# Kernel tuning notes

Measured on AMD Instinct MI355X. Metric: run time of the kernel, lower is better.

## Reference

```python
import math
import jax, jax.numpy as jnp
from jax import lax

D_MODEL = 1024
BATCH = 16
SEQ = 2048
DEPTH = 4

GRID_W = 64
CTX_LEN = 256
N_MIXERS = 3
N_MOD = 9
D_FF = 2816
MACARON_W = 0.5
NORM_EPS = 1e-6
NEG_INF = -1e9

DA_HEADS = 8
DA_HEAD_DIM = 64
DA_Q_BLOCK = 128
ROPE_BASE = 10000.0
ROPE_PAIRS = DA_HEAD_DIM // 4

NA_HEADS = 16
NA_HEAD_DIM = D_MODEL // NA_HEADS
NA_ROWS = 8
NA_COLS = 16

RW_HEAD = 64
RW_HEADS = D_MODEL // RW_HEAD
RW_DECAY_LORA = 64
RW_AAA_LORA = 64
RW_GATE_LORA = 160
RW_LN_EPS = 64e-5


def _rmsnorm(h, g):
    hf = h.astype(jnp.float32)
    hf = hf * lax.rsqrt(jnp.mean(hf * hf, axis=-1, keepdims=True) + NORM_EPS)
    return hf.astype(h.dtype) * g


def _modulate(h, shift, scale):
    return h * (1 + scale) + shift


def _ffn_sublayer(h, mod, g_pre, g_post, w_in, w_out):
    shift, scale, gate = mod
    u = _modulate(_rmsnorm(h, g_pre), shift, scale)
    a, b = jnp.split(u @ w_in, 2, axis=-1)
    y = (jax.nn.silu(a) * b) @ w_out
    return h + MACARON_W * gate * _rmsnorm(y, g_post)


def _axial_rope_tables(seq_len):
    t = jnp.arange(seq_len)
    pos = jnp.stack([t // GRID_W, t % GRID_W], axis=-1).astype(jnp.float32)
    freq = ROPE_BASE ** (-jnp.arange(ROPE_PAIRS, dtype=jnp.float32) / ROPE_PAIRS)
    ang = pos[:, :, None] * freq
    return jnp.cos(ang), jnp.sin(ang)


def _axial_rope(x, cos, sin):
    d = x.shape[-1]
    xr = x.reshape(x.shape[:-1] + (2, 2, d // 4))
    x1, x2 = xr[..., 0, :], xr[..., 1, :]
    bshape = (cos.shape[0],) + (1,) * (x.ndim - 3) + (2, d // 4)
    c = cos.reshape(bshape).astype(x.dtype)
    s = sin.reshape(bshape).astype(x.dtype)
    return jnp.stack([x1 * c - x2 * s, x2 * c + x1 * s], axis=-2).reshape(x.shape)


def _attend(q, k, v):
    s = jnp.einsum('bthd,bkhd->bhtk', q, k).astype(jnp.float32)
    p = jax.nn.softmax(s, axis=-1).astype(v.dtype)
    return jnp.einsum('bhtk,bkhd->bthd', p, v)


def _diff_attend(q, k, v, lam):
    s = jnp.einsum('bthjd,bkhjd->bhjtk', q, k).astype(jnp.float32)
    p = jax.nn.softmax(s, axis=-1)
    p = p[:, :, 0] - lam.astype(jnp.float32) * p[:, :, 1]
    return jnp.einsum('bhtk,bkhe->bthe', p.astype(v.dtype), v)


def _diff_attention(uc, ux, w_in, w_out, lam_vec, subln_g, lam_init, cos, sin, need_ctx):
    B, S, D = ux.shape
    H, d = DA_HEADS, DA_HEAD_DIM

    def proj(u):
        L = u.shape[1]
        q, k, v = jnp.split(u @ w_in, 3, axis=-1)
        return (q.reshape(B, L, H, 2, d) * d ** -0.5, k.reshape(B, L, H, 2, d), v.reshape(B, L, H, 2 * d))

    qc, kc, vc = proj(uc)
    qx, kx, vx = proj(ux)
    qx = _axial_rope(qx, cos, sin)
    kx = _axial_rope(kx, cos, sin)
    lam = (jnp.exp(jnp.sum(lam_vec[0] * lam_vec[1])) - jnp.exp(jnp.sum(lam_vec[2] * lam_vec[3]))
           + lam_init)
    k_all = jnp.concatenate([kc, kx], axis=1)
    v_all = jnp.concatenate([vc, vx], axis=1)
    nb = S // DA_Q_BLOCK
    qb = jnp.moveaxis(qx.reshape(B, nb, DA_Q_BLOCK, H, 2, d), 1, 0)
    ox = lax.map(lambda q: _diff_attend(q, k_all, v_all, lam), qb)
    ox = jnp.moveaxis(ox, 0, 1).reshape(B, S, H, 2 * d)

    def out(o):
        o = _rmsnorm(o, subln_g) * (1 - lam_init)
        return o.reshape(o.shape[0], o.shape[1], H * 2 * d) @ w_out

    yx = out(ox)
    yc = out(_diff_attend(qc, kc, vc, lam)) if need_ctx else None
    return yc, yx


def _neighbourhood_attention(uc, ux, w_in, w_out, rpb, need_ctx):
    B, S, D = ux.shape
    C = uc.shape[1]
    H, d = NA_HEADS, NA_HEAD_DIM
    rows = S // GRID_W
    kr = min(NA_ROWS, rows)

    def proj(u):
        L = u.shape[1]
        q, k, v = jnp.split(u @ w_in, 3, axis=-1)
        return q.reshape(B, L, H, d) * d ** -0.5, k.reshape(B, L, H, d), v.reshape(B, L, H, d)

    qc, kc, vc = proj(uc)
    qx, kx, vx = proj(ux)
    q_grid = qx.reshape(B, rows, GRID_W, H, d)
    k_grid = kx.reshape(B, rows, GRID_W, H, d)
    v_grid = vx.reshape(B, rows, GRID_W, H, d)
    col = jnp.arange(GRID_W)
    col_start = jnp.clip(col - NA_COLS // 2, 0, GRID_W - NA_COLS)
    col_in = (col[None, :] >= col_start[:, None]) & (col[None, :] < col_start[:, None] + NA_COLS)
    col_off = jnp.clip(col[None, :] - col[:, None] + NA_COLS - 1, 0, 2 * NA_COLS - 2)
    col_bias = jnp.where(col_in, rpb[:, :, col_off].astype(jnp.float32), NEG_INF)

    def row_block(r):
        rs = jnp.clip(r - kr // 2, 0, rows - kr)
        q = lax.dynamic_index_in_dim(q_grid, r, axis=1, keepdims=False)
        kb = lax.dynamic_slice_in_dim(k_grid, rs, kr, axis=1)
        vb = lax.dynamic_slice_in_dim(v_grid, rs, kr, axis=1)
        bias = jnp.swapaxes(col_bias[:, rs + jnp.arange(kr) - r + NA_ROWS - 1], 1, 2)
        s_lat = jnp.einsum('bqhd,brkhd->bhqrk', q, kb).astype(jnp.float32) + bias
        s_ctx = jnp.einsum('bqhd,bchd->bhqc', q, kc).astype(jnp.float32)
        s = jnp.concatenate([s_ctx, s_lat.reshape(B, H, GRID_W, kr * GRID_W)], axis=-1)
        p = jax.nn.softmax(s, axis=-1).astype(vx.dtype)
        p_ctx = p[..., :C]
        p_lat = p[..., C:].reshape(B, H, GRID_W, kr, GRID_W)
        return (jnp.einsum('bhqc,bchd->bqhd', p_ctx, vc)
                + jnp.einsum('bhqrk,brkhd->bqhd', p_lat, vb))

    ox = lax.map(row_block, jnp.arange(rows))
    yx = jnp.moveaxis(ox, 0, 1).reshape(B, S, D) @ w_out
    yc = _attend(qc, kc, vc).reshape(B, C, D) @ w_out if need_ctx else None
    return yc, yx


def _rwkv7_prep(u, mu, w_in, w0, w1, w2, a0, a1, a2, g1, g2, k_k, k_a):
    B, L, D = u.shape
    H, N = RW_HEADS, RW_HEAD
    f32 = jnp.float32
    zero = jnp.zeros_like(u[:, :1])
    xx = 0.5 * (jnp.concatenate([zero, u[:, :-1]], axis=1) + jnp.concatenate([u[:, 1:], zero], axis=1)) - u
    xr, xw, xk, xv, xa, xg = [u + xx * mu[j] for j in range(6)]
    w_r, w_k, w_v = jnp.split(w_in, 3, axis=1)
    r = xr @ w_r
    k = xk @ w_k
    v = xv @ w_v
    lora_w = jnp.einsum('zblr,zrd->zbld', jnp.tanh(jnp.einsum('bld,zdr->zblr', xw, w1)), w2)
    w_log = -jax.nn.softplus(-(w0[:, None, None, :] + lora_w).astype(f32)) - 0.5
    decay = jnp.exp(-jnp.exp(w_log))
    a = jax.nn.sigmoid(a0[:, None, None, :]
                       + jnp.einsum('zblr,zrd->zbld', jnp.einsum('bld,zdr->zblr', xa, a1), a2))
    g = jax.nn.sigmoid(xg @ g1) @ g2
    kk = (k * k_k).reshape(B, L, H, N).astype(f32)
    kk = kk / jnp.maximum(jnp.linalg.norm(kk, axis=-1, keepdims=True), 1e-12)
    kd = k[None] * (1 + (a - 1) * k_a)

    def heads(t):
        return t.reshape(t.shape[:-1] + (H, N)).astype(f32)

    def two(t):
        return jnp.broadcast_to(t, (2,) + t.shape)

    def orient(t):
        t = jnp.stack([t[0], jnp.flip(t[1], axis=1)])
        return jnp.moveaxis(t, 2, 0)

    scan_in = (orient(two(heads(r))), orient(heads(decay)), orient(heads(kd)),
               orient(two(heads(v))), orient(two(-kk)), orient(kk[None] * heads(a)))
    return scan_in, (r, kd, v, g)


def _wkv7_scan(state0, r, w, k, v, a, b):
    def step(S, inp):
        rt, wt, kt, vt, at, bt = inp
        sa = jnp.einsum('zbhvk,zbhk->zbhv', S, at)
        S = S * wt[..., None, :] + sa[..., :, None] * bt[..., None, :] + vt[..., :, None] * kt[..., None, :]
        return S, jnp.einsum('zbhvk,zbhk->zbhv', S, rt)
    return lax.scan(step, state0, (r, w, k, v, a, b))


def _rwkv7_readout(y, r, kd, v, g, r_k, ln_g, ln_b, w_out):
    B, L, D = r.shape
    H, N = RW_HEADS, RW_HEAD
    y = jnp.moveaxis(y, 0, 2)
    y = y[0] + jnp.flip(y[1], axis=1)
    mean = jnp.mean(y, axis=-1, keepdims=True)
    var = jnp.mean(jnp.square(y - mean), axis=-1, keepdims=True)
    y = ((y - mean) * lax.rsqrt(var + RW_LN_EPS)).reshape(B, L, D).astype(r.dtype) * ln_g + ln_b
    rh = r.reshape(B, L, H, N)
    kh = (kd[0] + kd[1]).reshape(B, L, H, N)
    bonus = jnp.sum(rh * kh * r_k, axis=-1, keepdims=True) * v.reshape(B, L, H, N)
    return ((y + bonus.reshape(B, L, D)) * g) @ w_out


def _rwkv7_mixer(uc, ux, mu, w_in, w_out, w0, w1, w2, a0, a1, a2, g1, g2, k_k, k_a, r_k,
                 ln_g, ln_b, need_ctx):
    B = ux.shape[0]
    in_c, aux_c = _rwkv7_prep(uc, mu, w_in, w0, w1, w2, a0, a1, a2, g1, g2, k_k, k_a)
    in_x, aux_x = _rwkv7_prep(ux, mu, w_in, w0, w1, w2, a0, a1, a2, g1, g2, k_k, k_a)
    s0 = jnp.zeros((2, B, RW_HEADS, RW_HEAD, RW_HEAD), jnp.float32)
    s_ctx, y_c = _wkv7_scan(s0, *in_c)
    _, y_x = _wkv7_scan(s_ctx, *in_x)
    yx = _rwkv7_readout(y_x, *aux_x, r_k, ln_g, ln_b, w_out)
    yc = _rwkv7_readout(y_c, *aux_c, r_k, ln_g, ln_b, w_out) if need_ctx else None
    return yc, yx


def setup_inputs(seed: int = 0) -> dict:
    key = jax.random.key(seed)
    ks = iter(jax.random.split(key, 48))
    f32 = jnp.float32
    D, F = D_MODEL, D_FF
    n_a, n_b, n_c = [len(range(m, DEPTH, N_MIXERS)) for m in range(N_MIXERS)]

    def nrm(shape, scale):
        return jax.random.normal(next(ks), shape, f32) * scale

    def gain(shape):
        return 1.0 + nrm(shape, 0.05)

    return {
        'x': nrm((BATCH, SEQ, D), 1.0),
        'c': nrm((BATCH, D), 1.0),
        'ctx': nrm((BATCH, CTX_LEN, D), 1.0),
        'c_ctx': nrm((D,), 1.0),
        'ada_w': nrm((DEPTH, D, N_MOD * D), 0.5 * D ** -0.5),
        'ada_b': nrm((DEPTH, N_MOD * D), 0.02),
        'norm_g': gain((DEPTH, 6, D)),
        'ffn_w_in': nrm((DEPTH, 2, D, 2 * F), D ** -0.5),
        'ffn_w_out': nrm((DEPTH, 2, F, D), F ** -0.5),
        'da_w_in': nrm((n_a, D, 3 * D), D ** -0.5),
        'da_w_out': nrm((n_a, D, D), D ** -0.5),
        'da_lambda': nrm((n_a, 4, DA_HEAD_DIM), 0.1),
        'da_subln_g': gain((n_a, 2 * DA_HEAD_DIM)),
        'na_w_in': nrm((n_b, D, 3 * D), D ** -0.5),
        'na_w_out': nrm((n_b, D, D), D ** -0.5),
        'na_rpb': nrm((n_b, NA_HEADS, 2 * NA_ROWS - 1, 2 * NA_COLS - 1), 0.2),
        'rw_mu': jax.random.uniform(next(ks), (n_c, 6, D), f32),
        'rw_w_in': nrm((n_c, D, 3 * D), D ** -0.5),
        'rw_w_out': nrm((n_c, D, D), D ** -0.5),
        'rw_w0': jax.random.uniform(next(ks), (n_c, 2, D), f32, -6.0, -1.0),
        'rw_w1': nrm((n_c, 2, D, RW_DECAY_LORA), D ** -0.5),
        'rw_w2': nrm((n_c, 2, RW_DECAY_LORA, D), 0.1 * RW_DECAY_LORA ** -0.5),
# ... rest of the reference not shown
```

## Files before the change

### kernel.hip

```cpp
#include <hip/hip_runtime.h>
#include <hip/hip_cooperative_groups.h>
#include <cstdio>
#include <cstdint>
namespace cg = cooperative_groups;
#ifndef REP_MASK
#define REP_MASK 0
#endif

#define LAS __attribute__((address_space(3)))
#define DI __device__ __forceinline__
typedef unsigned short bf16_t;
typedef short bf16x8 __attribute__((ext_vector_type(8)));
typedef short s16x4 __attribute__((ext_vector_type(4)));
typedef float f32x2 __attribute__((ext_vector_type(2)));
typedef float f32x4 __attribute__((ext_vector_type(4)));
typedef float f32x16 __attribute__((ext_vector_type(16)));
typedef unsigned u32x4 __attribute__((ext_vector_type(4)));
typedef unsigned u32x2 __attribute__((ext_vector_type(2)));
typedef __bf16 bf2_t __attribute__((ext_vector_type(2)));

constexpr int DM = 1024, NB = 16, SEQ = 2048, CTX = 256, LROW = 2304, MROWS = NB * LROW, FF = 2816, NMOD = 9216;
constexpr float NORM_EPS = 1e-6f;
constexpr float LOG2E = 1.4426950408889634f;
constexpr float QSCALE = 0.125f * LOG2E;
// ... 134 lines not shown
#define PG8_LDA(dst, b, h) do { _Pragma("unroll") for (int m = 0; m < 4; ++m) _Pragma("unroll") for (int k = 0; k < 2; ++k) dst[m][k] = *(const LAS bf16x8*)(lds + PG8_SA(b, h) + aoff + m * 2048 + k * 1024); } while (0)
#define PG8_LDB(dst, b, h) do { _Pragma("unroll") for (int n = 0; n < 2; ++n) _Pragma("unroll") for (int k = 0; k < 2; ++k) dst[n][k] = *(const LAS bf16x8*)(lds + PG8_SB(b, h) + boff + n * 2048 + k * 1024); } while (0)
#define PG8_MMA(ai, bj, At, Bt) do { __builtin_amdgcn_s_setprio(1); _Pragma("unroll") for (int m = 0; m < 4; ++m) _Pragma("unroll") for (int n = 0; n < 2; ++n) _Pragma("unroll") for (int k = 0; k < 2; ++k) \
        acc[ai][bj][m][n] = __builtin_amdgcn_mfma_f32_16x16x32_bf16(Bt[n][k], At[m][k], acc[ai][bj][m][n], 0, 0, 0); __builtin_amdgcn_s_setprio(0); } while (0)
#define PG8_WAIT_V(n) asm volatile("s_waitcnt vmcnt(" #n ")" ::: "memory")
#define PG8_WAIT_L(n) asm volatile("s_waitcnt lgkmcnt(" #n ")" ::: "memory")
#define PG8_BAR __builtin_amdgcn_s_barrier()
#define PG8_SCHED __builtin_amdgcn_sched_barrier(0)
    Unit cur, nxt; int ui = 0;
    if (!S.next(0, cur)) return;
    f32x4 acc[2][2][4][2];
#pragma unroll
    for (int a = 0; a < 2; ++a)
#pragma unroll
        for (int b = 0; b < 2; ++b)
#pragma unroll
            for (int m = 0; m < 4; ++m)
#pragma unroll
                for (int n = 0; n < 2; ++n) acc[a][b][m][n] = (f32x4){0.f, 0.f, 0.f, 0.f};
    bf16x8 At[4][2], B0[2][2], B1[2][2];
    const char* cA = (const char*)g.A + (size_t)cur.pm * tstepA; const char* cB = (const char*)g.Bt + (size_t)cur.pn * tstepB;
    PG8_STAGE(PG8_SB(0, 0), cB, voffB); PG8_STAGE(PG8_SB(0, 1), cB + hstepB, voffB); PG8_STAGE(PG8_SA(0, 0), cA, voffA); PG8_STAGE(PG8_SA(0, 1), cA + hstepA, voffA);
    if (wr == 1) PG8_BAR;
    PG8_WAIT_V(2); PG8_BAR;
    PG8_STAGE(PG8_SB(1, 0), cB + kstep, voffB); PG8_STAGE(PG8_SA(1, 0), cA + kstep, voffA); PG8_STAGE(PG8_SB(1, 1), cB + hstepB + kstep, voffB);
    PG8_WAIT_V(6); PG8_BAR;
    for (;;) {
        const bool has_next = S.next(ui + 1, nxt);
        const char* nA = has_next ? (const char*)g.A + (size_t)nxt.pm * tstepA : cA; const char* nB = has_next ? (const char*)g.Bt + (size_t)nxt.pn * tstepB : cB;
        for (int t = 0; t < nt; t += 2) {
            const bool last = (t == nt - 2);
            const char* a1 = cA + (size_t)(t + 1) * kstep;
            const char* a2 = last ? nA : cA + (size_t)(t + 2) * kstep; const char* b2 = last ? nB : cB + (size_t)(t + 2) * kstep;
            const char* a3 = a2 + kstep; const char* b3 = b2 + kstep;
            PG8_LDB(B0, 0, 0); PG8_LDB(B1, 0, 1); PG8_SCHED; PG8_LDA(At, 0, 0); PG8_STAGE(PG8_SA(1, 1), a1 + hstepA, voffA);
            PG8_WAIT_V(8); PG8_WAIT_L(0); PG8_BAR; PG8_MMA(0, 0, At, B0); PG8_MMA(0, 1, At, B1); PG8_BAR; PG8_SCHED;
            PG8_LDA(At, 0, 1); PG8_STAGE(PG8_SB(0, 0), b2, voffB); PG8_STAGE(PG8_SB(0, 1), b2 + hstepB, voffB); PG8_STAGE(PG8_SA(0, 0), a2, voffA);
            PG8_WAIT_V(8); PG8_WAIT_L(0); PG8_BAR; PG8_MMA(1, 0, At, B0); PG8_MMA(1, 1, At, B1); PG8_BAR; PG8_SCHED;
            PG8_LDB(B0, 1, 0); PG8_LDB(B1, 1, 1); PG8_SCHED; PG8_LDA(At, 1, 0); PG8_STAGE(PG8_SA(0, 1), a2 + hstepA, voffA);
            PG8_WAIT_V(8); PG8_WAIT_L(0); PG8_BAR; PG8_MMA(0, 0, At, B0); PG8_MMA(0, 1, At, B1); PG8_BAR; PG8_SCHED;
            PG8_LDA(At, 1, 1); PG8_STAGE(PG8_SB(1, 0), b3, voffB); PG8_STAGE(PG8_SB(1, 1), b3 + hstepB, voffB); PG8_STAGE(PG8_SA(1, 0), a3, voffA);
            PG8_WAIT_V(8); PG8_WAIT_L(0); PG8_BAR; PG8_MMA(1, 0, At, B0); PG8_MMA(1, 1, At, B1); PG8_BAR; PG8_SCHED;
        }
        if (wr == 0) PG8_BAR;
        E(acc, cur, wr, wc, fr, fq);
        if (!has_next) break;
#pragma unroll
        for (int a = 0; a < 2; ++a)
#pragma unroll
            for (int b = 0; b < 2; ++b)
#pragma unroll
                for (int m = 0; m < 4; ++m)
#pragma unroll
                    for (int n = 0; n < 2; ++n) acc[a][b][m][n] = (f32x4){0.f, 0.f, 0.f, 0.f};
        cur = nxt; cA = nA; cB = nB; ++ui;
        if (wr == 1) PG8_BAR;
    }
    PG8_WAIT_V(0);
    PG8_BAR;
#undef PG8_SA
#undef PG8_SB
#undef PG8_STAGE
#undef PG8_LDA
#undef PG8_LDB
#undef PG8_MMA
#undef PG8_WAIT_V
#undef PG8_WAIT_L
#undef PG8_BAR
#undef PG8_SCHED
}
}

struct Args { const float* in[32]; float* out; unsigned char* ws; };

struct Frame {
    LAS unsigned char* lds;
    int tid, lane, wave, vcu, G, gw, NGW, bx;
    const float* const* in;
};
enum { I_X = 0, I_C, I_CTX, I_CCTX, I_ADAW, I_ADAB, I_NORMG, I_FWIN, I_FWOUT, I_DAWIN, I_DAWOUT, I_DALAM, I_DASUB, I_NAWIN, I_NAWOUT, I_NARPB,
       I_RWMU, I_RWWIN, I_RWWOUT, I_RWW0, I_RWW1, I_RWW2, I_RWA0, I_RWA1, I_RWA2, I_RWG1, I_RWG2, I_RWKK, I_RWKA, I_RWRK, I_RWLNG, I_RWLNB };

DI void conv_item(const float* W, int ldw, int k0, int n0, int kmax, const float* mu, bf16_t* dst, int ldd, int dst_row0, int dst_k0, LAS float* scr, int lane) {
#pragma unroll 8
    for (int i = 0; i < 32; ++i) { const int kk = 2 * i + (lane >> 5); const int k = k0 + kk;
        float v = 0.f; if (k < kmax) { v = W[(size_t)k * ldw + n0 + (lane & 31)]; if (mu) v *= mu[k]; }
        scr[kk * 33 + (lane & 31)] = v; }
    asm volatile("s_waitcnt lgkmcnt(0)" ::: "memory");
    const int c = lane & 7;
#pragma unroll
    for (int j = 0; j < 4; ++j) { const int n = (lane >> 3) + 8 * j; const LAS float* s = scr + (8 * c) * 33 + n;
        u32x4 o; o.x = pk2(s[0 * 33], s[1 * 33]); o.y = pk2(s[2 * 33], s[3 * 33]); o.z = pk2(s[4 * 33], s[5 * 33]); o.w = pk2(s[6 * 33], s[7 * 33]);
        *(u32x4*)(dst + (size_t)(dst_row0 + n) * ldd + dst_k0 + k0 + 8 * c) = o; }
    asm volatile("s_waitcnt lgkmcnt(0)" ::: "memory");
}

DI void convert_layer(Frame& F, unsigned char* ws, int l) {
    bf16_t* WB = (bf16_t*)(ws + WS_WB);
    LAS float* scr = (LAS float*)(F.lds + F.wave * 16384);
    const int kind = l % 3, slot = l / 3;
    constexpr int I_FIN = 16 * 176, I_FOUT = 44 * 32, I_MIN = 16 * 96, I_MOUT = 16 * 32;
    const float* fwin = F.in[I_FWIN] + (size_t)l * 2 * 1024 * 5632;
    const float* fwout = F.in[I_FWOUT] + (size_t)l * 2 * 2816 * 1024;
    int nitems = 2 * I_FIN + 2 * I_FOUT + I_MOUT;
    if (kind == 2) nitems += 2 * I_MIN + 4 * 16 * 2 * 2 + 16 * 5 * 2 + 4 * 32 + 96;
    else nitems += I_MIN;
    for (int it = F.gw; it < nitems; it += F.NGW) {
        int r = it;
        if (r < 2 * I_FIN) { const int s = r / I_FIN; r -= s * I_FIN; const int kb = r / 176, nb = r % 176, n0 = nb * 32;
            const int hf = n0 / 2816, rem = n0 % 2816, p = rem / 128, i = rem % 128;
            conv_item(fwin + (size_t)s * 1024 * 5632, 5632, kb * 64, n0, 1024, nullptr, WB + (s ? WB_IN1 : WB_IN0), 1024, p * 256 + hf * 128 + i, 0, scr, F.lane); continue; }
        r -= 2 * I_FIN;
        if (r < 2 * I_FOUT) { const int s = r / I_FOUT; r -= s * I_FOUT; const int kb = r / 32, nb = r % 32;
            conv_item(fwout + (size_t)s * 2816 * 1024, 1024, kb * 64, nb * 32, 2816, nullptr, WB + (s ? WB_OUT1 : WB_OUT0), 2816, nb * 32, 0, scr, F.lane); continue; }
        r -= 2 * I_FOUT;
        if (r < I_MOUT) { const float* w = kind == 0 ? F.in[I_DAWOUT] + (size_t)slot * 1024 * 1024 : kind == 1 ? F.in[I_NAWOUT] : F.in[I_RWWOUT];
            const int kb = r / 32, nb = r % 32;
            conv_item(w, 1024, kb * 64, nb * 32, 1024, nullptr, WB + WB_MIXOUT, 1024, nb * 32, 0, scr, F.lane); continue; }
        r -= I_MOUT;
        if (kind != 2) { const float* w = kind == 0 ? F.in[I_DAWIN] + (size_t)slot * 1024 * 3072 : F.in[I_NAWIN];
            const int kb = r / 96, nb = r % 96;
            conv_item(w, 3072, kb * 64, nb * 32, 1024, nullptr, WB + WB_MIXIN, 1024, nb * 32, 0, scr, F.lane); continue; }
        const float* mu = F.in[I_RWMU];
        if (r < 2 * I_MIN) { const int var = r / I_MIN; r -= var * I_MIN; const int kb = r / 96, nb = r % 96, n0 = nb * 32;
            const int mj = n0 < 1024 ? 0 : (n0 < 2048 ? 2 : 3);
            conv_item(F.in[I_RWWIN], 3072, kb * 64, n0, 1024, var ? mu + mj * 1024 : nullptr, WB + WB_MIXIN, 2048, n0, var * 1024, scr, F.lane); continue; }
        r -= 2 * I_MIN;
        if (r < 4 * 16 * 2 * 2) { const int var = r & 1; r >>= 1; const int nb = r & 1; r >>= 1; const int kb = r & 15; r >>= 4; const int dir = r & 1, isa = r >> 1;
            const float* w = (isa ? F.in[I_RWA1] : F.in[I_RWW1]) + (size_t)dir * 1024 * 64;
            conv_item(w, 64, kb * 64, nb * 32, 1024, var ? mu + (isa ? 4 : 1) * 1024 : nullptr, WB + WB_MIXIN, 2048, (isa ? 3200 : 3072) + dir * 64 + nb * 32, var * 1024, scr, F.lane); continue; }
        r -= 4 * 16 * 2 * 2;
        if (r < 16 * 5 * 2) { const int var = r & 1; r >>= 1; const int nb = r % 5, kb = r / 5;
            conv_item(F.in[I_RWG1], 160, kb * 64, nb * 32, 1024, var ? mu + 5 * 1024 : nullptr, WB + WB_MIXIN, 2048, 3328 + nb * 32, var * 1024, scr, F.lane); continue; }
        r -= 16 * 5 * 2;
        if (r < 4 * 32) { const int kb = r / 32, nb = r % 32;
            conv_item(F.in[I_RWG2], 1024, kb * 64, nb * 32, 160, nullptr, WB + WB_G2T, 256, nb * 32, 0, scr, F.lane); continue; }
        r -= 4 * 32;
        { bf16_t* z = WB + WB_MIXIN + (size_t)(3488 + r) * 2048;
#pragma unroll
          for (int j = 0; j < 4; ++j) *(u32x4*)(z + (j * 64 + F.lane) * 8) = (u32x4){0u, 0u, 0u, 0u}; }
    }
}

DI void phase0(Frame& F, unsigned char* ws) {
    LAS float* sl = (LAS float*)F.lds;
    LAS float* part = (LAS float*)(F.lds + 69632);
    float* MOD = (float*)(ws + WS_MOD);
    for (int i = F.tid; i < 17 * 1024; i += 512) { const float v = i < 16384 ? F.in[I_C][i] : F.in[I_CCTX][i - 16384]; sl[i] = v / (1.f + expf(-v)); }
    __syncthreads();
    for (int item = F.vcu; item < 4 * 72; item += F.G) {
        const int l = item / 72, n0 = (item % 72) * 128;
        const float* W = F.in[I_ADAW] + (size_t)l * 1024 * NMOD + n0 + 2 * F.lane;
        float acc[17][2];
#pragma unroll
        for (int r = 0; r < 17; ++r) { acc[r][0] = 0.f; acc[r][1] = 0.f; }
        const int kbase = F.wave * 128;
        for (int k4 = 0; k4 < 128; k4 += 4) {
            f32x2 w[4];
#pragma unroll
            for (int e = 0; e < 4; ++e) w[e] = *(const f32x2*)(W + (size_t)(kbase + k4 + e) * NMOD);
#pragma unroll
            for (int r = 0; r < 17; ++r) { const f32x4 s = *(const LAS f32x4*)(sl + r * 1024 + kbase + k4);
#pragma unroll
                for (int e = 0; e < 4; ++e) { acc[r][0] += s[e] * w[e].x; acc[r][1] += s[e] * w[e].y; } }
        }
#pragma unroll
        for (int r = 0; r < 17; ++r) *(LAS f32x2*)(part + (F.wave * 17 + r) * 128 + 2 * F.lane) = (f32x2){acc[r][0], acc[r][1]};
        __syncthreads();
        for (int idx = F.tid; idx < 17 * 128; idx += 512) { const int r = idx >> 7, cI = idx & 127; float s = 0.f;
#pragma unroll
            for (int w = 0; w < 8; ++w) s += part[(w * 17 + r) * 128 + cI];
            MOD[((size_t)l * 17 + r) * NMOD + n0 + cI] = s + F.in[I_ADAB][(size_t)l * NMOD + n0 + cI]; }
        __syncthreads();
    }
    if (F.bx == 0) {
        for (int i = F.tid; i < 3456; i += 512) ((unsigned*)(ws + WS_BAR))[i] = 0u;
        float* cosT = (float*)(ws + WS_ROPE); float* sinT = cosT + 1024;
        for (int i = F.tid; i < 1024; i += 512) { const int pos = i >> 4, p = i & 15; const float fr = powf(10000.f, -(float)p / 16.f); const float ang = (float)pos * fr; cosT[i] = cosf(ang); sinT[i] = sinf(ang); }
        if (F.tid < 2) { const float* lv = F.in[I_DALAM] + F.tid * 256; float d0 = 0.f, d1 = 0.f;
            for (int i = 0; i < 64; ++i) { d0 += lv[i] * lv[64 + i]; d1 += lv[128 + i] * lv[192 + i]; }
            const float li = 0.8f - 0.6f * expf(-0.3f * (float)(F.tid * 3));
            float* lam = (float*)(ws + WS_LAM); lam[2 * F.tid] = expf(d0) - expf(d1) + li; lam[2 * F.tid + 1] = li; }
    }
    __syncthreads();
    convert_layer(F, ws, 0);
}

struct RowPass {
    const float* hsrc_lat; const float* hsrc_ctx; float* hdst_lat; float* hdst_ctx;
    const bf16_t* Y;
    const float* gpost; int gate_idx; float coef; int lpost;
    const float* gpre; int shift_idx; int lpre;
    bf16_t* U; int ldu; int skip_ctx;
};
DI void row_pass(Frame& F, unsigned char* ws, const RowPass& P, int row_lo, int row_hi, int widx, int nw) {
    const float* MOD = (const float*)(ws + WS_MOD);
    const int rpw = (row_hi - row_lo + nw - 1) / nw;
    const int rbeg = row_lo + widx * rpw, rend = min(rbeg + rpw, row_hi);
    if (rbeg >= rend) return;
    const int l4 = 4 * F.lane;
    f32x4 gpo[4], gpr[4], gat[4], shf[4], scl[4];
#pragma unroll
    for (int j = 0; j < 4; ++j) { gpo[j] = *(const f32x4*)(P.gpost + l4 + 256 * j); gpr[j] = P.gpre ? *(const f32x4*)(P.gpre + l4 + 256 * j) : (f32x4){0.f, 0.f, 0.f, 0.f}; }
    int cur_mrow = -1;
    f32x4 hn[4]; u32x2 yn[4];
#define RP_ADDR(row, isctx, hoff) const int _b = (row) / LROW, _t = (row) % LROW; const bool isctx = _t < CTX; \
        const size_t hoff = isctx ? ((size_t)_b * CTX + _t) * DM : ((size_t)_b * SEQ + (_t - CTX)) * DM;
#define RP_LOAD(row) do { RP_ADDR(row, ic_, ho_) if (!(ic_ && P.skip_ctx)) { const float* hs_ = (ic_ ? P.hsrc_ctx : P.hsrc_lat) + ho_ + l4; \
        _Pragma("unroll") for (int j = 0; j < 4; ++j) hn[j] = *(const f32x4*)(hs_ + 256 * j); \
        if (P.Y) { const bf16_t* yr_ = P.Y + (size_t)(row) * DM + l4; _Pragma("unroll") for (int j = 0; j < 4; ++j) yn[j] = *(const u32x2*)(yr_ + 256 * j); } } } while (0)
    RP_LOAD(rbeg);
    for (int row = rbeg; row < rend; ++row) {
        f32x4 h[4]; u32x2 yv[4];
#pragma unroll
        for (int j = 0; j < 4; ++j) { h[j] = hn[j]; yv[j] = yn[j]; }
        if (row + 1 < rend) RP_LOAD(row + 1);
        RP_ADDR(row, isctx, hoff)
        if (isctx && P.skip_ctx) continue;
        float* hd = (isctx ? P.hdst_ctx : P.hdst_lat) + hoff + l4;
        const bool copy_h = ((isctx ? P.hsrc_ctx : P.hsrc_lat) != (isctx ? P.hdst_ctx : P.hdst_lat));
        const int mrow = isctx ? 16 : _b;
        if (mrow != cur_mrow) { cur_mrow = mrow;
            const float* gate = MOD + ((size_t)P.lpost * 17 + mrow) * NMOD + P.gate_idx * DM + l4;
            const float* sh = MOD + ((size_t)P.lpre * 17 + mrow) * NMOD + P.shift_idx * DM + l4;
#pragma unroll
            for (int j = 0; j < 4; ++j) { gat[j] = *(const f32x4*)(gate + 256 * j) * P.coef; shf[j] = *(const f32x4*)(sh + 256 * j); scl[j] = *(const f32x4*)(sh + DM + 256 * j) + 1.f; } }
        if (P.Y) {
            f32x4 y[4]; float ss = 0.f;
#pragma unroll
            for (int j = 0; j < 4; ++j) { y[j] = (f32x4){bflo(yv[j].x), bfhi(yv[j].x), bflo(yv[j].y), bfhi(yv[j].y)};
                ss += (y[j].x * y[j].x + y[j].y * y[j].y) + (y[j].z * y[j].z + y[j].w * y[j].w); }
            const float rstd = 1.f / sqrtf(wave_sum(ss) * (1.f / DM) + NORM_EPS);
#pragma unroll
            for (int j = 0; j < 4; ++j) h[j] = h[j] + gat[j] * ((y[j] * rstd) * gpo[j]);
        }
        if (P.Y || copy_h) {
#pragma unroll
            for (int j = 0; j < 4; ++j) *(f32x4*)(hd + 256 * j) = h[j];
        }
        if (P.gpre) {
            float ss = 0.f;
#pragma unroll
            for (int j = 0; j < 4; ++j) ss += (h[j].x * h[j].x + h[j].y * h[j].y) + (h[j].z * h[j].z + h[j].w * h[j].w);
            const float rstd = 1.f / sqrtf(wave_sum(ss) * (1.f / DM) + NORM_EPS);
            bf16_t* ur = P.U + (size_t)row * P.ldu + l4;
#pragma unroll
            for (int j = 0; j < 4; ++j) { const f32x4 u = ((h[j] * rstd) * gpr[j]) * scl[j] + shf[j];
// ... 189 lines not shown
    u32x4 st[2];
#define NA_ROW(t) ((t) < 4 ? 64 * (t) : CTX + (rlo + (t) - 4) * 64)
#define NA_LOAD(t) do { const bf16_t* _g = gb + (size_t)(NA_ROW(t) + srow) * 3072; st[0] = *(const u32x4*)_g; st[1] = *(const u32x4*)(_g + 1024); } while (0)
#define NA_STORE(buf) do { *(LAS u32x4*)(lds + (buf) * STG + lbase) = st[0]; *(LAS u32x4*)(lds + (buf) * STG + 64 * KP + (sch >> 2) * 4096 + srow * 64 + (sch & 3) * 16) = st[1]; } while (0)
    const bf16_t* qp = QKV + (size_t)q_row * 3072 + h * 64 + 8 * hh;
    bf16x8 qr[4];
#pragma unroll
    for (int d0 = 0; d0 < 4; ++d0) qr[d0] = *(const bf16x8*)(qp + 16 * d0);
    f32x16 o[2];
#pragma unroll
    for (int d = 0; d < 2; ++d)
#pragma unroll
        for (int i = 0; i < 16; ++i) o[d][i] = 0.f;
    float m_run = 0.f, l_run = 0.f;
    f32x16 negm;
#pragma unroll
    for (int i = 0; i < 16; ++i) negm[i] = 0.f;
    const int cs = min(max(cq - 8, 0), 48);
    NA_LOAD(0); NA_STORE(0); __syncthreads();
    for (int t = 0; t < NT; ++t) {
        const int cur = t & 1;
        if (t + 1 < NT) NA_LOAD(t + 1);
        const int ri = rlo + t - 4;
        const bool active = (t < 4) || (ri >= rs_w && ri <= rs_w + 7);
        if (active) {
            LAS const unsigned char* Kb = lds + cur * STG + r * KP + hh * 16;
            LAS const unsigned char* Vb = lds + cur * STG + 64 * KP;
            f32x16 p0 = negm, p1 = negm;
#pragma unroll
            for (int d0 = 0; d0 < 4; ++d0) { const bf16x8 k0 = *(const LAS bf16x8*)(Kb + d0 * 32), k1 = *(const LAS bf16x8*)(Kb + 32 * KP + d0 * 32);
                p0 = mfma32(k0, qr[d0], p0); p1 = mfma32(k1, qr[d0], p1); }
            if (t >= 4) {
                LAS const float* bt = rpbL + (ri - rw + 7) * 31 + 15 - cq;
#pragma unroll
                for (int i = 0; i < 16; ++i) { const int ck = (i & 3) + 8 * (i >> 2) + 4 * hh;
                    { const bool in = (ck >= cs) && (ck < cs + 16); const float bv = bt[in ? ck : cq]; p0[i] = in ? p0[i] + bv : -1e30f; }
                    { const int ck2 = ck + 32; const bool in = (ck2 >= cs) && (ck2 < cs + 16); const float bv = bt[in ? ck2 : cq]; p1[i] = in ? p1[i] + bv : -1e30f; } }
            }
            softmax_pv<2>(p0, p1, o, negm, m_run, l_run, t == 0, wsf, Vb, KP, r, hh, lane);
        }
        if (t + 1 < NT) NA_STORE(cur ^ 1);
        LDS_BARRIER();
    }
#undef NA_ROW
#undef NA_LOAD
#undef NA_STORE
    const float lt = l_run + __shfl_xor(l_run, 32);
    if (hh == 0) wsf[r] = 1.f / lt;
    const int orow0 = (ctxq ? b * LROW : b * LROW + CTX + R * 256) + 32 * wid;
#pragma unroll
    for (int g4 = 0; g4 < 4; ++g4) { const f32x4 a4 = *(const LAS f32x4*)(wsf + 8 * g4 + 4 * hh);
#pragma unroll
        for (int e = 0; e < 4; ++e) { const int i = 4 * g4 + e; const int q = 8 * g4 + 4 * hh + e;
            bf16_t* op = O + (size_t)(orow0 + q) * DM + h * 64 + r;
            op[0] = (bf16_t)(pk2(o[0][i] * a4[e], 0.f) & 0xffffu); op[32] = (bf16_t)(pk2(o[1][i] * a4[e], 0.f) & 0xffffu); } }
    __syncthreads();
}

DI void na_phase(Frame& F, unsigned char* ws) {
    const bf16_t* QKV = (const bf16_t*)(ws + WS_ACT); bf16_t* O = (bf16_t*)(ws + WS_U);
    for (int u = F.vcu; u < 2048 + 256; u += F.G) {
        if (u < 2048) { const int bh = u >> 3, R = u & 7; na_unit(F.lds, F.tid, QKV, O, F.in[I_NARPB], bh >> 4, bh & 15, R, 0); }
        else { const int bh = u - 2048; na_unit(F.lds, F.tid, QKV, O, F.in[I_NARPB], bh >> 4, bh & 15, 0, 1); }
    }
}

template <int CTRL> DI float dppf(float x) { return __int_as_float(__builtin_amdgcn_update_dpp(0, __float_as_int(x), CTRL, 0xf, 0xf, false)); }
DI float allred8(float x) {
    float a, b, c;
    asm volatile("s_nop 1\n\tv_add_f32_dpp %0, %1, %1 row_half_mirror row_mask:0xf bank_mask:0xf bound_ctrl:1" : "=v"(a) : "v"(x));
    asm volatile("s_nop 1\n\tv_add_f32_dpp %0, %1, %1 quad_perm:[1,0,3,2] row_mask:0xf bank_mask:0xf bound_ctrl:1" : "=v"(b) : "v"(a));
    asm volatile("s_nop 1\n\tv_add_f32_dpp %0, %1, %1 quad_perm:[2,3,0,1] row_mask:0xf bank_mask:0xf bound_ctrl:1" : "=v"(c) : "v"(b));
    return c;
}
DI float allred8_ref(float x) { x += dppf<0x141>(x); x += dppf<0xB1>(x); x += dppf<0x4E>(x); return x; }
DI float allred16(float x) { x += dppf<0x128>(x); x += dppf<0x124>(x); x += dppf<0x122>(x); x += dppf<0x121>(x); return x; }
DI void rwkv_scan(Frame& F, unsigned char* ws) {
    const bf16_t* X = (const bf16_t*)(ws + WS_ACT);
    bf16_t* Y0 = (bf16_t*)(ws + WS_U) + (size_t)MROWS * DM;
    bf16_t* Y1 = (bf16_t*)(ws + WS_Y);
    float* CD = (float*)(ws + WS_CD);
    const int tid = F.tid, lane = F.lane, g = tid >> 8, gt = tid & 255, gwv = (tid >> 6) & 3;
    LAS float* buf = (LAS float*)(F.lds) + g * 5120;
    LAS float* ybuf = (LAS float*)(F.lds + 40960) + g * 1024;
    LAS float* red = (LAS float*)(F.lds + 49152) + g * 128;
    for (int s0 = F.vcu * 2; s0 < 512; s0 += F.G * 2) {
        const int s = s0 + g, dir = s >> 8, b = (s >> 4) & 15, h = s & 15;
        const int ch = 16 * gwv + (lane & 15), chn = h * 64 + ch, rq = lane >> 4;
        bf16x8 bw[2], ba[2];
#pragma unroll
        for (int ks = 0; ks < 2; ++ks) { u32x4 pw, pa;
#pragma unroll
            for (int e = 0; e < 4; ++e) { const int k = 32 * ks + 8 * rq + 2 * e;
                pw[e] = pk2(F.in[I_RWW2][(size_t)(dir * 64 + k) * 1024 + chn], F.in[I_RWW2][(size_t)(dir * 64 + k + 1) * 1024 + chn]);
                pa[e] = pk2(F.in[I_RWA2][(size_t)(dir * 64 + k) * 1024 + chn], F.in[I_RWA2][(size_t)(dir * 64 + k + 1) * 1024 + chn]); }
            bw[ks] = __builtin_bit_cast(bf16x8, pw); ba[ks] = __builtin_bit_cast(bf16x8, pa); }
        const float w0c = F.in[I_RWW0][dir * 1024 + chn], a0c = F.in[I_RWA0][dir * 1024 + chn], kkc = F.in[I_RWKK][chn], kac = F.in[I_RWKA][chn], rkc = F.in[I_RWRK][chn];
        const bf16_t* Xb = X + (size_t)(b * LROW) * 3584;
        bf16_t* Yd = (dir ? Y1 : Y0) + (size_t)(b * LROW) * DM + h * 64;
        float* CDd = CD + ((size_t)dir * MROWS + (size_t)b * LROW) * 16 + h;
        f32x2 S2[8];
#pragma unroll
        for (int i = 0; i < 8; ++i) S2[i] = (f32x2){0.f, 0.f};
        bf16x8 Bs[2];
        Bs[0] = (bf16x8){0, 0, 0, 0, 0, 0, 0, 0}; Bs[1] = Bs[0];
        const int vl = lane & 15, kq = lane >> 4;
        bf16x8 ahw[2], aha[2]; bf16_t rr_[4], kr_[4], vr_[4];
#define SC_RLO(c) (dir ? (((c) < 16 ? 255 - 16 * (c) : 2559 - 16 * (c)) - 15) : 16 * (c))
#define SC_LOAD(c) do { const int _rlo = SC_RLO(c); const bf16_t* _p = Xb + (size_t)(_rlo + (lane & 15)) * 3584 + 3072 + dir * 64 + 8 * rq; \
        ahw[0] = *(const bf16x8*)_p; ahw[1] = *(const bf16x8*)(_p + 32); aha[0] = *(const bf16x8*)(_p + 128); aha[1] = *(const bf16x8*)(_p + 160); \
        _Pragma("unroll") for (int j = 0; j < 4; ++j) { const bf16_t* _q = Xb + (size_t)(_rlo + 4 * rq + j) * 3584 + chn; rr_[j] = _q[0]; kr_[j] = _q[1024]; vr_[j] = _q[2048]; } } while (0)
        SC_LOAD(0);
        for (int c = 0; c < 144; ++c) {
            const int rlo = SC_RLO(c);
            LAS float* cb = buf;
            f32x4 accw = {0.f, 0.f, 0.f, 0.f}, acca = {0.f, 0.f, 0.f, 0.f};
#pragma unroll
            for (int ks = 0; ks < 2; ++ks) { accw = __builtin_amdgcn_mfma_f32_16x16x32_bf16(ahw[ks], bw[ks], accw, 0, 0, 0); acca = __builtin_amdgcn_mfma_f32_16x16x32_bf16(aha[ks], ba[ks], acca, 0, 0, 0); }
            float dec[4], av[4], kkv[4], kd[4], rv[4], vv[4];
#pragma unroll
            for (int j = 0; j < 4; ++j) {
                const float z = w0c + accw[j]; dec[j] = fast_exp(-0.6065306597126334f * sigmoidf_(z));
                av[j] = sigmoidf_(a0c + acca[j]);
                const float kx = bf2f(kr_[j]); rv[j] = bf2f(rr_[j]); vv[j] = bf2f(vr_[j]);
                kkv[j] = kx * kkc; kd[j] = kx * (1.f + (av[j] - 1.f) * kac);
                const float nsq = allred16(kkv[j] * kkv[j]), cp = allred16(rv[j] * kd[j] * rkc);
                if ((lane & 15) == 0) { red[(4 * rq + j) * 4 + gwv] = nsq; red[64 + (4 * rq + j) * 4 + gwv] = cp; }
            }
            LDS_BARRIER();
            const bf16_t rr_s[4] = {rr_[0], rr_[1], rr_[2], rr_[3]};
#pragma unroll
            for (int j = 0; j < 4; ++j) {
                const int rr = 4 * rq + j, js = dir ? 15 - rr : rr;
                const f32x4 n4 = *(const LAS f32x4*)(red + rr * 4);
                const float inv = __builtin_amdgcn_rsqf(fmaxf((n4.x + n4.y) + (n4.z + n4.w), 1e-24f));
                const float kkn = kkv[j] * inv;
                LAS float* d = cb + js * 320 + ch;
                d[0] = dec[j]; d[64] = kkn * av[j]; d[128] = kd[j]; d[192] = vv[j];
                LAS bf16_t* db = (LAS bf16_t*)(cb + js * 320 + 256) + ch;
                db[0] = (bf16_t)(pk2(-kkn, 0.f) & 0xffffu); db[64] = rr_s[j];
            }
            if (gt < 16) { const f32x4 c4 = *(const LAS f32x4*)(red + 64 + gt * 4); CDd[(size_t)(rlo + gt) * 16] = (c4.x + c4.y) + (c4.z + c4.w); }
            if (c + 1 < 144) SC_LOAD(c + 1);
            LDS_BARRIER();
            bf16x8 oa[2][2], orr[2][2]; f32x4 ow[2][4]; float ovt[2];
#define SC_OPS(P, js_) do { LAS const float* sb_ = cb + (js_) * 320; LAS const bf16_t* ab_ = (LAS const bf16_t*)(sb_ + 256) + 8 * kq; \
                oa[P][0] = *(const LAS bf16x8*)(ab_); oa[P][1] = *(const LAS bf16x8*)(ab_ + 32); orr[P][0] = *(const LAS bf16x8*)(ab_ + 64); orr[P][1] = *(const LAS bf16x8*)(ab_ + 96); \
                _Pragma("unroll") for (int s_ = 0; s_ < 2; ++s_) { LAS const float* ob2_ = sb_ + 32 * s_ + 8 * kq; ow[P][2 * s_] = *(const LAS f32x4*)(ob2_); ow[P][2 * s_ + 1] = *(const LAS f32x4*)(ob2_ + 4); } \
                ovt[P] = sb_[192 + 16 * gwv + vl]; } while (0)
            SC_OPS(0, 0);
#pragma unroll
            for (int js = 0; js < 16; ++js) {
                const int P = js & 1;
                f32x4 obv[4], odv[4];
                { LAS const float* sb_ = cb + js * 320 + 8 * kq;
#pragma unroll
                  for (int s_ = 0; s_ < 2; ++s_) { obv[2 * s_] = *(const LAS f32x4*)(sb_ + 32 * s_ + 64); obv[2 * s_ + 1] = *(const LAS f32x4*)(sb_ + 32 * s_ + 68); odv[2 * s_] = *(const LAS f32x4*)(sb_ + 32 * s_ + 128); odv[2 * s_ + 1] = *(const LAS f32x4*)(sb_ + 32 * s_ + 132); } }
                __builtin_amdgcn_sched_barrier(0);
                if (js + 1 < 16) SC_OPS(P ^ 1, js + 1);
                __builtin_amdgcn_sched_barrier(0);
                f32x4 acs = {0.f, 0.f, 0.f, 0.f};
                acs = __builtin_amdgcn_mfma_f32_16x16x32_bf16(oa[P][0], Bs[0], acs, 0, 0, 0); acs = __builtin_amdgcn_mfma_f32_16x16x32_bf16(oa[P][1], Bs[1], acs, 0, 0, 0);
                const float vt = ovt[P];
                const float sa = acs[0];
#pragma unroll
                for (int s_ = 0; s_ < 2; ++s_) {
                    const f32x4 w0 = ow[P][2 * s_], w1 = ow[P][2 * s_ + 1], b0 = obv[2 * s_], b1 = obv[2 * s_ + 1], d0 = odv[2 * s_], d1 = odv[2 * s_ + 1];
                    S2[4 * s_ + 0] = S2[4 * s_ + 0] * (f32x2){w0.x, w0.y} + ((f32x2){b0.x, b0.y} * sa + (f32x2){d0.x, d0.y} * vt);
                    S2[4 * s_ + 1] = S2[4 * s_ + 1] * (f32x2){w0.z, w0.w} + ((f32x2){b0.z, b0.w} * sa + (f32x2){d0.z, d0.w} * vt);
                    S2[4 * s_ + 2] = S2[4 * s_ + 2] * (f32x2){w1.x, w1.y} + ((f32x2){b1.x, b1.y} * sa + (f32x2){d1.x, d1.y} * vt);
                    S2[4 * s_ + 3] = S2[4 * s_ + 3] * (f32x2){w1.z, w1.w} + ((f32x2){b1.z, b1.w} * sa + (f32x2){d1.z, d1.w} * vt);
                    u32x4 pk; pk.x = pk2(S2[4 * s_ + 0].x, S2[4 * s_ + 0].y); pk.y = pk2(S2[4 * s_ + 1].x, S2[4 * s_ + 1].y); pk.z = pk2(S2[4 * s_ + 2].x, S2[4 * s_ + 2].y); pk.w = pk2(S2[4 * s_ + 3].x, S2[4 * s_ + 3].y);
                    Bs[s_] = __builtin_bit_cast(bf16x8, pk);
                }
                f32x4 acy = {0.f, 0.f, 0.f, 0.f};
                acy = __builtin_amdgcn_mfma_f32_16x16x32_bf16(orr[P][0], Bs[0], acy, 0, 0, 0); acy = __builtin_amdgcn_mfma_f32_16x16x32_bf16(orr[P][1], Bs[1], acy, 0, 0, 0);
                if (kq == 0) ybuf[js * 64 + 16 * gwv + vl] = acy[0];
                __builtin_amdgcn_sched_barrier(0);
            }
#undef SC_OPS
            LDS_BARRIER();
            { const int rr = gt >> 4, c4 = (gt & 15) * 4, js = dir ? 15 - rr : rr;
              const f32x4 yv = *(const LAS f32x4*)(ybuf + js * 64 + c4);
              *(u32x2*)(Yd + (size_t)(rlo + rr) * DM + c4) = (u32x2){pk2(yv.x, yv.y), pk2(yv.z, yv.w)}; }
        }
#undef SC_RLO
#undef SC_LOAD
        __syncthreads();
    }
}

DI void rwkv_readout(Frame& F, unsigned char* ws) {
    const bf16_t* X = (const bf16_t*)(ws + WS_ACT);
    bf16_t* G = (bf16_t*)(ws + WS_U);
    const bf16_t* Y0 = G + (size_t)MROWS * DM; const bf16_t* Y1 = (const bf16_t*)(ws + WS_Y);
    const float* CD = (const float*)(ws + WS_CD);
    const int c0 = 16 * F.lane, hd = F.lane >> 2;
    for (int row = F.gw; row < MROWS; row += F.NGW) {
        float y[16], vv[16], gg[16];
#pragma unroll
        for (int j = 0; j < 2; ++j) {
            const u32x4 a = *(const u32x4*)(Y0 + (size_t)row * DM + c0 + 8 * j), bq = *(const u32x4*)(Y1 + (size_t)row * DM + c0 + 8 * j);
            const u32x4 v4 = *(const u32x4*)(X + (size_t)row * 3584 + 2048 + c0 + 8 * j), g4 = *(const u32x4*)(G + (size_t)row * DM + c0 + 8 * j);
#pragma unroll
            for (int e = 0; e < 4; ++e) { y[8 * j + 2 * e] = bflo(a[e]) + bflo(bq[e]); y[8 * j + 2 * e + 1] = bfhi(a[e]) + bfhi(bq[e]);
                vv[8 * j + 2 * e] = bflo(v4[e]); vv[8 * j + 2 * e + 1] = bfhi(v4[e]); gg[8 * j + 2 * e] = bflo(g4[e]); gg[8 * j + 2 * e + 1] = bfhi(g4[e]); }
        }
        float s = 0.f;
#pragma unroll
        for (int i = 0; i < 16; ++i) s += y[i];
        s += __shfl_xor(s, 1); s += __shfl_xor(s, 2);
        const float mean = s * (1.f / 64.f); float q = 0.f;
#pragma unroll
        for (int i = 0; i < 16; ++i) { y[i] -= mean; q += y[i] * y[i]; }
        q += __shfl_xor(q, 1); q += __shfl_xor(q, 2);
        const float rstd = 1.f / sqrtf(q * (1.f / 64.f) + 64e-5f);
        const float cc = CD[(size_t)row * 16 + hd] + CD[((size_t)MROWS + row) * 16 + hd];
        u32x4 o[2];
#pragma unroll
        for (int j = 0; j < 2; ++j)
#pragma unroll
            for (int e = 0; e < 4; ++e) { const int i = 8 * j + 2 * e;
                const float z0 = ((y[i] * rstd) * F.in[I_RWLNG][c0 + i] + F.in[I_RWLNB][c0 + i] + cc * vv[i]) * gg[i];
                const float z1 = ((y[i + 1] * rstd) * F.in[I_RWLNG][c0 + i + 1] + F.in[I_RWLNB][c0 + i + 1] + cc * vv[i + 1]) * gg[i + 1];
                o[j][e] = pk2(z0, z1); }
        *(u32x4*)(G + (size_t)row * DM + c0) = o[0]; *(u32x4*)(G + (size_t)row * DM + c0 + 8) = o[1];
    }
}


#define XB_TMO      128
#define XB_XCNT(j)  (256  + 64 * (j))
#define XB_XSUB(j)  (1280 + 64 * (j))
#define XB_XGEN(j)  (2304 + 64 * (j))
#define XB_TOP      3328
#define XB_TOPGEN   3392
#define XCD_BAR_WORDS 3456
#define XB_SPIN_CAP (1u << 18)
DI unsigned xb_ld(unsigned* p)              { return __hip_atomic_load(p, __ATOMIC_RELAXED, __HIP_MEMORY_SCOPE_AGENT); }
DI unsigned xb_add(unsigned* p, unsigned v) { return __hip_atomic_fetch_add(p, v, __ATOMIC_RELAXED, __HIP_MEMORY_SCOPE_AGENT); }
DI unsigned xb_xcc_id() { return (unsigned)__builtin_amdgcn_s_getreg((3 << 11) | 20) & 0xFu; }
#define XB_SPIN(cond, bar) do { unsigned _sp = 0; while (cond) { __builtin_amdgcn_s_sleep(1); \
    if ((++_sp & 255u) == 0u) { if (xb_ld(&(bar)[XB_TMO])) break; if (_sp > XB_SPIN_CAP) { atomicAdd(&(bar)[XB_TMO], 1u); break; } } } } while (0)
struct XcdBarrier { unsigned* bar; unsigned x; volatile LAS unsigned* st; };
DI XcdBarrier xcd_barrier_post(unsigned* bar, volatile LAS unsigned* st) {
    XcdBarrier b; b.bar = bar; b.x = xb_xcc_id(); b.st = st;
    if (threadIdx.x == 0) (void)xb_add(&bar[XB_XCNT(b.x)], 1u);
    return b;
}
DI void xcd_barrier_complete(unsigned* bar, unsigned x, unsigned& nloc, unsigned& nx) {
    const unsigned G = gridDim.x * gridDim.y * gridDim.z;
    unsigned sum, cnt, mine, sp = 0u;
    for (;;) {
        sum = 0u; cnt = 0u; mine = 0u;
#pragma unroll
        for (unsigned j = 0; j < 16; ++j) { const unsigned c = xb_ld(&bar[XB_XCNT(j)]); sum += c; cnt += (c > 0u) ? 1u : 0u; mine = (j == x) ? c : mine; }
        if (sum == G) break;
        __builtin_amdgcn_s_sleep(1);
        if ((++sp & 255u) == 0u) { if (xb_ld(&bar[XB_TMO])) break; if (sp > XB_SPIN_CAP) { atomicAdd(&bar[XB_TMO], 1u); break; } }
    }
    nloc = mine > 0u ? mine : 1u; nx = cnt > 0u ? cnt : 1u;
}
DI void xcd_barrier(const XcdBarrier& b) {
    asm volatile("s_waitcnt vmcnt(0)" ::: "memory");
    __syncthreads();
    if (threadIdx.x == 0) {
        unsigned* bar = b.bar;
        __builtin_amdgcn_s_waitcnt(0);
// ... 149 lines not shown
```

Before: 10.17 ms.

## Double-buffer RWKV scan output and prefetch adaLN weights in register batches

The RWKV scan now double-buffers its per-chunk output buffer in LDS and writes chunk c-1's output after the next barrier. This removes one LDS barrier per chunk from the serial scan loop. The adaLN modulation GEMV now prefetches the next 16 weight rows into registers while computing the current ones. The weight conversion routine issues all 32 global loads before the LDS stores. These changes raise register and LDS use, and the ybuf move shifts the reduction buffer offset.

```diff
diff --git a/kernel.hip b/kernel.hip
--- a/kernel.hip
+++ b/kernel.hip
@@ -240,10 +240,15 @@
        I_RWMU, I_RWWIN, I_RWWOUT, I_RWW0, I_RWW1, I_RWW2, I_RWA0, I_RWA1, I_RWA2, I_RWG1, I_RWG2, I_RWKK, I_RWKA, I_RWRK, I_RWLNG, I_RWLNB };
 
 DI void conv_item(const float* W, int ldw, int k0, int n0, int kmax, const float* mu, bf16_t* dst, int ldd, int dst_row0, int dst_k0, LAS float* scr, int lane) {
-#pragma unroll 8
-    for (int i = 0; i < 32; ++i) { const int kk = 2 * i + (lane >> 5); const int k = k0 + kk;
-        float v = 0.f; if (k < kmax) { v = W[(size_t)k * ldw + n0 + (lane & 31)]; if (mu) v *= mu[k]; }
-        scr[kk * 33 + (lane & 31)] = v; }
+    float cv[32];
+#pragma unroll
+    for (int i = 0; i < 32; ++i) { const int k = k0 + 2 * i + (lane >> 5); cv[i] = (k < kmax) ? W[(size_t)k * ldw + n0 + (lane & 31)] : 0.f; }
+    if (mu) {
+#pragma unroll
+        for (int i = 0; i < 32; ++i) { const int k = k0 + 2 * i + (lane >> 5); cv[i] *= (k < kmax) ? mu[k] : 0.f; }
+    }
+#pragma unroll
+    for (int i = 0; i < 32; ++i) scr[(2 * i + (lane >> 5)) * 33 + (lane & 31)] = cv[i];
     asm volatile("s_waitcnt lgkmcnt(0)" ::: "memory");
     const int c = lane & 7;
 #pragma unroll
@@ -313,14 +318,23 @@
 #pragma unroll
         for (int r = 0; r < 17; ++r) { acc[r][0] = 0.f; acc[r][1] = 0.f; }
         const int kbase = F.wave * 128;
-        for (int k4 = 0; k4 < 128; k4 += 4) {
-            f32x2 w[4];
-#pragma unroll
-            for (int e = 0; e < 4; ++e) w[e] = *(const f32x2*)(W + (size_t)(kbase + k4 + e) * NMOD);
-#pragma unroll
-            for (int r = 0; r < 17; ++r) { const f32x4 s = *(const LAS f32x4*)(sl + r * 1024 + kbase + k4);
-#pragma unroll
-                for (int e = 0; e < 4; ++e) { acc[r][0] += s[e] * w[e].x; acc[r][1] += s[e] * w[e].y; } }
+        f32x2 wn[16];
+#pragma unroll
+        for (int e = 0; e < 16; ++e) wn[e] = *(const f32x2*)(W + (size_t)(kbase + e) * NMOD);
+        for (int k16 = 0; k16 < 128; k16 += 16) {
+            f32x2 w[16];
+#pragma unroll
+            for (int e = 0; e < 16; ++e) w[e] = wn[e];
+            if (k16 + 16 < 128) {
+#pragma unroll
+                for (int e = 0; e < 16; ++e) wn[e] = *(const f32x2*)(W + (size_t)(kbase + k16 + 16 + e) * NMOD);
+            }
+#pragma unroll
+            for (int q = 0; q < 4; ++q)
+#pragma unroll
+                for (int r = 0; r < 17; ++r) { const f32x4 s = *(const LAS f32x4*)(sl + r * 1024 + kbase + k16 + 4 * q);
+#pragma unroll
+                    for (int e = 0; e < 4; ++e) { acc[r][0] += s[e] * w[4 * q + e].x; acc[r][1] += s[e] * w[4 * q + e].y; } }
         }
 #pragma unroll
         for (int r = 0; r < 17; ++r) *(LAS f32x2*)(part + (F.wave * 17 + r) * 128 + 2 * F.lane) = (f32x2){acc[r][0], acc[r][1]};
@@ -676,8 +690,8 @@
     float* CD = (float*)(ws + WS_CD);
     const int tid = F.tid, lane = F.lane, g = tid >> 8, gt = tid & 255, gwv = (tid >> 6) & 3;
     LAS float* buf = (LAS float*)(F.lds) + g * 5120;
-    LAS float* ybuf = (LAS float*)(F.lds + 40960) + g * 1024;
-    LAS float* red = (LAS float*)(F.lds + 49152) + g * 128;
+    LAS float* ybuf0 = (LAS float*)(F.lds + 40960) + g * 2048;
+    LAS float* red = (LAS float*)(F.lds + 57344) + g * 128;
     for (int s0 = F.vcu * 2; s0 < 512; s0 += F.G * 2) {
         const int s = s0 + g, dir = s >> 8, b = (s >> 4) & 15, h = s & 15;
         const int ch = 16 * gwv + (lane & 15), chn = h * 64 + ch, rq = lane >> 4;
@@ -704,10 +718,14 @@
 #define SC_LOAD(c) do { const int _rlo = SC_RLO(c); const bf16_t* _p = Xb + (size_t)(_rlo + (lane & 15)) * 3584 + 3072 + dir * 64 + 8 * rq; \
         ahw[0] = *(const bf16x8*)_p; ahw[1] = *(const bf16x8*)(_p + 32); aha[0] = *(const bf16x8*)(_p + 128); aha[1] = *(const bf16x8*)(_p + 160); \
         _Pragma("unroll") for (int j = 0; j < 4; ++j) { const bf16_t* _q = Xb + (size_t)(_rlo + 4 * rq + j) * 3584 + chn; rr_[j] = _q[0]; kr_[j] = _q[1024]; vr_[j] = _q[2048]; } } while (0)
+#define SC_OUT(cc) do { const int rr_o = gt >> 4, c4_o = (gt & 15) * 4, js_o = dir ? 15 - rr_o : rr_o; const int rlo_o = SC_RLO(cc); \
+        const f32x4 yv_o = *(const LAS f32x4*)(ybuf0 + ((cc) & 1) * 1024 + js_o * 64 + c4_o); \
+        *(u32x2*)(Yd + (size_t)(rlo_o + rr_o) * DM + c4_o) = (u32x2){pk2(yv_o.x, yv_o.y), pk2(yv_o.z, yv_o.w)}; } while (0)
         SC_LOAD(0);
         for (int c = 0; c < 144; ++c) {
             const int rlo = SC_RLO(c);
             LAS float* cb = buf;
+            LAS float* ybuf = ybuf0 + (c & 1) * 1024;
             f32x4 accw = {0.f, 0.f, 0.f, 0.f}, acca = {0.f, 0.f, 0.f, 0.f};
 #pragma unroll
             for (int ks = 0; ks < 2; ++ks) { accw = __builtin_amdgcn_mfma_f32_16x16x32_bf16(ahw[ks], bw[ks], accw, 0, 0, 0); acca = __builtin_amdgcn_mfma_f32_16x16x32_bf16(aha[ks], ba[ks], acca, 0, 0, 0); }
@@ -722,6 +740,7 @@
                 if ((lane & 15) == 0) { red[(4 * rq + j) * 4 + gwv] = nsq; red[64 + (4 * rq + j) * 4 + gwv] = cp; }
             }
             LDS_BARRIER();
+            if (c > 0) SC_OUT(c - 1);
             const bf16_t rr_s[4] = {rr_[0], rr_[1], rr_[2], rr_[3]};
 #pragma unroll
             for (int j = 0; j < 4; ++j) {
@@ -773,11 +792,10 @@
                 __builtin_amdgcn_sched_barrier(0);
             }
 #undef SC_OPS
-            LDS_BARRIER();
-            { const int rr = gt >> 4, c4 = (gt & 15) * 4, js = dir ? 15 - rr : rr;
-              const f32x4 yv = *(const LAS f32x4*)(ybuf + js * 64 + c4);
-              *(u32x2*)(Yd + (size_t)(rlo + rr) * DM + c4) = (u32x2){pk2(yv.x, yv.y), pk2(yv.z, yv.w)}; }
-        }
+        }
+        LDS_BARRIER();
+        SC_OUT(143);
+#undef SC_OUT
 #undef SC_RLO
 #undef SC_LOAD
         __syncthreads();
```

Result: no change. 10.04 ms (-1.3%).
